# Kernel optimization log

Measured on AMD Instinct MI355X. Metric: run time of the kernel, lower is better.

The kernel has to match this reference:

```python
"""Hybrid decoder trunk: 2 interleaved layers (Jamba / Qwen3-Next style), mixer = layer % 2.

Layer 0: sliding-window (128) grouped-query attention with learned per-head sinks,
         ALiBi distance penalty and per-head QK RMS-norm, in banded 128-query blocks.
Layer 1: HGRN2 gated linear recurrence with state expansion (per-head 128x128 state),
         forget gate with learned layer-dependent lower bound, chunkwise form, output gate.
Every layer: mixer sub-layer then squared-ReLU MLP, each pre-RMSNorm + adaLN shift/scale/gate
from a per-sequence conditioning vector c.

Inputs : x (BATCH, SEQ, D_MODEL) f32, c (BATCH, D_MODEL) f32, plus parameters.
Output : (BATCH, SEQ, D_MODEL)
"""
import math
import jax, jax.numpy as jnp
from jax import lax

D_MODEL = 2048
BATCH = 1
SEQ = 8192
DEPTH = 2

N_MIXERS = 2
N_ATTN = (DEPTH + 1) // 2
N_HGRN = DEPTH // 2

ATTN_HEAD_DIM = 64
ATTN_HEADS = D_MODEL // ATTN_HEAD_DIM
ATTN_KV_HEADS = ATTN_HEADS // 8
ATTN_GROUP = ATTN_HEADS // ATTN_KV_HEADS
WINDOW = 128
BLOCK = 128
ATTN_Q_DIM = ATTN_HEADS * ATTN_HEAD_DIM
ATTN_KV_DIM = ATTN_KV_HEADS * ATTN_HEAD_DIM
ATTN_IN_DIM = ATTN_Q_DIM + 2 * ATTN_KV_DIM
ATTN_SCALE = 1.0 / math.sqrt(ATTN_HEAD_DIM)

HGRN_EXPAND = 128
HGRN_HEADS = D_MODEL // HGRN_EXPAND
HGRN_DK = HGRN_EXPAND
HGRN_DV = D_MODEL // HGRN_HEADS
HGRN_FDIM = HGRN_HEADS * HGRN_DK
HGRN_IDIM = HGRN_HEADS * HGRN_DV
HGRN_IN_DIM = 2 * HGRN_FDIM + 2 * HGRN_IDIM
HGRN_SCALE = 1.0 / math.sqrt(HGRN_DK)
CHUNK = 64

D_FF = 4 * D_MODEL
N_MOD = 6
EPS = 1e-6


def rms_norm(x, gain):
    xf = x.astype(jnp.float32)
    y = xf * lax.rsqrt(jnp.mean(xf * xf, axis=-1, keepdims=True) + EPS)
    return (y * gain.astype(jnp.float32)).astype(x.dtype)


def modulate(h, shift, scale):
    return h * (1.0 + scale[:, None, :]) + shift[:, None, :]


def alibi_slopes(n_heads):
    return jnp.exp2(-8.0 * jnp.arange(1, n_heads + 1, dtype=jnp.float32) / n_heads)


def swa_sink_attention(h, w_in, w_out, q_gain, k_gain, sinks):
    B, T, _ = h.shape
    nb = T // BLOCK
    proj = h @ w_in
    q, k, v = jnp.split(proj, [ATTN_Q_DIM, ATTN_Q_DIM + ATTN_KV_DIM], axis=-1)
    q = rms_norm(q.reshape(B, T, ATTN_HEADS, ATTN_HEAD_DIM), q_gain)
    k = rms_norm(k.reshape(B, T, ATTN_KV_HEADS, ATTN_HEAD_DIM), k_gain)
    v = v.reshape(B, T, ATTN_KV_HEADS, ATTN_HEAD_DIM)
    q = q.reshape(B, nb, BLOCK, ATTN_KV_HEADS, ATTN_GROUP, ATTN_HEAD_DIM)

    def band(a):
        ap = jnp.pad(a, ((0, 0), (BLOCK, 0), (0, 0), (0, 0)))
        ap = ap.reshape(B, nb + 1, BLOCK, ATTN_KV_HEADS, ATTN_HEAD_DIM)
        return jnp.concatenate([ap[:, :-1], ap[:, 1:]], axis=2)

    kb, vb = band(k), band(v)
    logits = jnp.einsum('bnqkgd,bnskd->bnkgqs', q, kb,
                        preferred_element_type=jnp.float32) * ATTN_SCALE

    kpos = jnp.arange(2 * BLOCK)
    dist = (jnp.arange(BLOCK) + BLOCK)[:, None] - kpos[None, :]
    in_band = (dist >= 0) & (dist < WINDOW)
    s_abs = (jnp.arange(nb) * BLOCK - BLOCK)[:, None, None] + kpos[None, None, :]
    valid = in_band[None] & (s_abs >= 0)
    slopes = alibi_slopes(ATTN_HEADS).reshape(ATTN_KV_HEADS, ATTN_GROUP)
    alibi = -slopes[:, :, None, None] * jnp.abs(dist).astype(jnp.float32)
    logits = jnp.where(valid[None, :, None, None], logits + alibi, -jnp.inf)

    sink = jnp.broadcast_to(
        sinks.astype(jnp.float32).reshape(1, 1, ATTN_KV_HEADS, ATTN_GROUP, 1, 1),
        logits.shape[:-1] + (1,))
    probs = jax.nn.softmax(jnp.concatenate([logits, sink], axis=-1), axis=-1)[..., :-1]
    out = jnp.einsum('bnkgqs,bnskd->bnqkgd', probs.astype(vb.dtype), vb)
    return out.reshape(B, T, ATTN_Q_DIM) @ w_out


def hgrn2_mixer(h, w_in, w_out, o_gain, lower_bound):
    B, T, _ = h.shape
    nc = T // CHUNK
    proj = (h @ w_in).astype(jnp.float32)
    q, f, v, g = jnp.split(proj, [HGRN_FDIM, 2 * HGRN_FDIM, 2 * HGRN_FDIM + HGRN_IDIM], axis=-1)
    q = jax.nn.silu(q) * HGRN_SCALE
    forget = lower_bound + (1.0 - lower_bound) * jax.nn.sigmoid(f)
    k = 1.0 - forget
    logf = jnp.log(forget)

    def to_chunks(a, d):
        return a.reshape(B, nc, CHUNK, HGRN_HEADS, d)

    q, k, logf = to_chunks(q, HGRN_DK), to_chunks(k, HGRN_DK), to_chunks(logf, HGRN_DK)
    v = to_chunks(v, HGRN_DV)
    b = jnp.cumsum(logf, axis=2)
    piv = b[:, :, CHUNK // 2 - 1:CHUNK // 2]

    causal = jnp.tril(jnp.ones((CHUNK, CHUNK), dtype=bool))
    a = jnp.einsum('bnchd,bnshd->bnhcs', q * jnp.exp(b - piv), k * jnp.exp(piv - b))
    a = jnp.where(causal, a, 0.0)
    o_intra = jnp.einsum('bnhcs,bnshv->bnchv', a, v)

    b_last = b[:, :, -1]
    upd = jnp.einsum('bnshd,bnshv->nbhdv', k * jnp.exp(b_last[:, :, None] - b), v)
    decay = jnp.exp(b_last).transpose(1, 0, 2, 3)

    def step(state, inp):
        dec, u = inp
        return dec[..., None] * state + u, state

    s0 = jnp.zeros((B, HGRN_HEADS, HGRN_DK, HGRN_DV), jnp.float32)
    _, s_before = lax.scan(step, s0, (decay, upd))
    o_inter = jnp.einsum('bnchd,nbhdv->bnchv', q * jnp.exp(b), s_before)

    o = (o_intra + o_inter).reshape(B, T, HGRN_HEADS, HGRN_DV)
    o = rms_norm(o, o_gain) * jax.nn.silu(g).reshape(B, T, HGRN_HEADS, HGRN_DV)
    return o.reshape(B, T, HGRN_IDIM).astype(h.dtype) @ w_out


def squared_relu_mlp(h, w1, w2):
    a = jax.nn.relu(h @ w1)
    return (a * a) @ w2


def setup_inputs(seed: int = 0) -> dict:
    key = jax.random.key(seed)
    ks = jax.random.split(key, 17)
    nrm = jax.random.normal
    f32 = jnp.float32
    x = nrm(ks[0], (BATCH, SEQ, D_MODEL), f32)
    c = nrm(ks[1], (BATCH, D_MODEL), f32)
    mod_w = nrm(ks[2], (DEPTH, D_MODEL, N_MOD * D_MODEL), f32) * (0.5 * D_MODEL ** -0.5)
    mod_b = nrm(ks[3], (DEPTH, N_MOD * D_MODEL), f32) * 0.02
    norm_mix = 1.0 + 0.05 * nrm(ks[4], (DEPTH, D_MODEL), f32)
    norm_mlp = 1.0 + 0.05 * nrm(ks[5], (DEPTH, D_MODEL), f32)
    attn_w_in = nrm(ks[6], (N_ATTN, D_MODEL, ATTN_IN_DIM), f32) * D_MODEL ** -0.5
    attn_w_out = nrm(ks[7], (N_ATTN, ATTN_Q_DIM, D_MODEL), f32) * ATTN_Q_DIM ** -0.5
    attn_q_gain = 1.0 + 0.05 * nrm(ks[8], (N_ATTN, ATTN_HEAD_DIM), f32)
    attn_k_gain = 1.0 + 0.05 * nrm(ks[9], (N_ATTN, ATTN_HEAD_DIM), f32)
    attn_sinks = nrm(ks[10], (N_ATTN, ATTN_HEADS), f32)
    hgrn_w_in = nrm(ks[11], (N_HGRN, D_MODEL, HGRN_IN_DIM), f32) * D_MODEL ** -0.5
    hgrn_w_out = nrm(ks[12], (N_HGRN, HGRN_IDIM, D_MODEL), f32) * HGRN_IDIM ** -0.5
    hgrn_o_gain = 1.0 + 0.05 * nrm(ks[13], (N_HGRN, HGRN_HEADS, HGRN_DV), f32)
    hgrn_lb_logits = 0.5 * nrm(ks[14], (DEPTH, HGRN_FDIM), f32)
    mlp_w1 = nrm(ks[15], (DEPTH, D_MODEL, D_FF), f32) * D_MODEL ** -0.5
    mlp_w2 = nrm(ks[16], (DEPTH, D_FF, D_MODEL), f32) * D_FF ** -0.5
    return {"x": x, "c": c, "mod_w": mod_w, "mod_b": mod_b,
            "norm_mix": norm_mix, "norm_mlp": norm_mlp,
            "attn_w_in": attn_w_in, "attn_w_out": attn_w_out,
            "attn_q_gain": attn_q_gain, "attn_k_gain": attn_k_gain, "attn_sinks": attn_sinks,
            "hgrn_w_in": hgrn_w_in, "hgrn_w_out": hgrn_w_out, "hgrn_o_gain": hgrn_o_gain,
            "hgrn_lb_logits": hgrn_lb_logits, "mlp_w1": mlp_w1, "mlp_w2": mlp_w2}


def reference(x, c, mod_w, mod_b, norm_mix, norm_mlp, attn_w_in, attn_w_out,
              attn_q_gain, attn_k_gain, attn_sinks, hgrn_w_in, hgrn_w_out, hgrn_o_gain,
              hgrn_lb_logits, mlp_w1, mlp_w2):
    lb_p = jax.nn.softmax(hgrn_lb_logits.astype(jnp.float32), axis=0)
    lower_bounds = jnp.cumsum(lb_p, axis=0) - lb_p[0]
    cond = jax.nn.silu(c)
    for i in range(DEPTH):
        mod = cond @ mod_w[i] + mod_b[i]
        sh1, sc1, g1, sh2, sc2, g2 = jnp.split(mod, N_MOD, axis=-1)
        h = modulate(rms_norm(x, norm_mix[i]), sh1, sc1)
        j = i // N_MIXERS
        if i % N_MIXERS == 0:
            y = swa_sink_attention(h, attn_w_in[j], attn_w_out[j], attn_q_gain[j],
                                   attn_k_gain[j], attn_sinks[j])
        else:
            y = hgrn2_mixer(h, hgrn_w_in[j], hgrn_w_out[j], hgrn_o_gain[j], lower_bounds[i])
        x = x + g1[:, None, :] * y
        h = modulate(rms_norm(x, norm_mlp[i]), sh2, sc2)
        x = x + g2[:, None, :] * squared_relu_mlp(h, mlp_w1[i], mlp_w2[i])
    return x
```

## Files before the change

kernel.hip:

```cpp
#include <hip/hip_runtime.h>
#include <hip/hip_cooperative_groups.h>
#include <cstdio>
#include <cstdint>
#include <cmath>
namespace pg8 {
#define PG8_LAS __attribute__((address_space(3)))
typedef unsigned short bf16_t;
typedef short bf16x8 __attribute__((ext_vector_type(8)));
typedef float f32x4 __attribute__((ext_vector_type(4)));
typedef unsigned u32x4 __attribute__((ext_vector_type(4)));
constexpr int BM = 256, BK = 64, HALF = 128, HTB = HALF * BK * 2  , STAGE_BYTES = 8 * HTB, NXCD = 8, WGM = 8;

__host__ __device__ __forceinline__ int lds_byte(int r, int c) { const int st = (r >> 4) * 2 + (c >> 5), rr = r & 15, cc = c & 31, ob = rr * 64 + cc * 2; return st * 1024 + (ob ^ (((ob >> 9) & 1) << 5)); }
__host__ __device__ __forceinline__ void stage_rc(int b, int& R, int& C) { const int st = b / 1024, sb = b % 1024, swz = sb ^ (((sb >> 9) & 1) << 5); R = (st >> 1) * 16 + swz / 64; C = (st & 1) * 32 + (swz % 64) / 2; }
__host__ __device__ __forceinline__ int perm32(int rho) { const int n = rho >> 4, i = rho & 15; return 8 * (i >> 2) + 4 * n + (i & 3); }

struct Unit { int pm, pn; };
struct Gemm { const bf16_t* A; const bf16_t* Bt; int M, N, K; };

struct StaticOrder {
    int nM, nN, nwg, G, c;
    __host__ __device__ void init(int M, int N, int G_, int c_) { nM = M / BM; nN = N / BM; nwg = nM * nN; G = G_; c = c_; }
    __host__ __device__ bool next(int i, Unit& u) const {
        const long L = (long)i * G + c; if (L >= nwg) return false;
// ... 44 lines not shown
        for (int ai = 0; ai < 2; ++ai)
#pragma unroll
            for (int m = 0; m < 4; ++m) { const size_t off = (size_t)(u.pm * BM + ai * HALF + wr * 64 + m * 16 + fr) * ldc + col0;
#pragma unroll
                for (int bj = 0; bj < 2; ++bj)
#pragma unroll
                    for (int n = 0; n < 2; ++n) { const f32x4 b = *(const f32x4*)(base + off + bj * HALF + n * 16);
                        *(f32x4*)(out + off + bj * HALF + n * 16) = b + gv[bj][n] * acc[ai][bj][m][n]; } }
    }
};
struct EpiHgrn {
    static constexpr bool PERM = true, AFTER_DRAIN = false;
    bf16_t* Qh; bf16_t* LOGF; bf16_t* Vh; bf16_t* Gh; const float* lb; float qscale; const float* bias; const PG8_LAS float* rs; mutable int slot;
    __device__ __forceinline__ void operator()(const f32x4 (&acc)[2][2][4][2], const Unit& u, int wr, int wc, int fr, int fq) const {
        const int type = u.pn >> 3;
        const int row0 = u.pm * BM + wr * 64 + fr, col0 = (u.pn & 7) * BM + wc * 32 + 8 * fq, bcol0 = u.pn * BM + wc * 32 + 8 * fq;
        const PG8_LAS float* rsu = rs + slot * 256 + wr * 64 + fr; ++slot;
        f32x4 bv[2][2];
#pragma unroll
        for (int bj = 0; bj < 2; ++bj) { bv[bj][0] = *(const f32x4*)(bias + bcol0 + bj * HALF); bv[bj][1] = *(const f32x4*)(bias + bcol0 + bj * HALF + 4); }
#pragma unroll
        for (int ai = 0; ai < 2; ++ai)
#pragma unroll
            for (int m = 0; m < 4; ++m) { const size_t roff = (size_t)(row0 + ai * HALF + m * 16) * 2048 + col0; const float rstd = rsu[ai * HALF + m * 16];
#pragma unroll
                for (int bj = 0; bj < 2; ++bj) {
                    f32x4 v0 = acc[ai][bj][m][0] * rstd + bv[bj][0], v1 = acc[ai][bj][m][1] * rstd + bv[bj][1];
                    if (type == 1) {
                        const f32x4 l0 = *(const f32x4*)(lb + col0 + bj * HALF), l1 = *(const f32x4*)(lb + col0 + bj * HALF + 4);
#pragma unroll
                        for (int e = 0; e < 4; ++e) {
                            const float s0 = fast_rcp(1.0f + __expf(-v0[e])), s1 = fast_rcp(1.0f + __expf(-v1[e]));
                            v0[e] = __logf(l0[e] + (1.0f - l0[e]) * s0); v1[e] = __logf(l1[e] + (1.0f - l1[e]) * s1); }
                        u32x4 w; w.x = cvt_pk_bf16(v0[0], v0[1]); w.y = cvt_pk_bf16(v0[2], v0[3]); w.z = cvt_pk_bf16(v1[0], v1[1]); w.w = cvt_pk_bf16(v1[2], v1[3]);
                        *(u32x4*)(LOGF + roff + bj * HALF) = w;
                    } else {
                        if (type == 0) {
#pragma unroll
                            for (int e = 0; e < 4; ++e) { v0[e] = silu_f(v0[e]) * qscale; v1[e] = silu_f(v1[e]) * qscale; }
                        } else if (type == 3) {
#pragma unroll
                            for (int e = 0; e < 4; ++e) { v0[e] = silu_f(v0[e]); v1[e] = silu_f(v1[e]); }
                        }
                        u32x4 w; w.x = cvt_pk_bf16(v0[0], v0[1]); w.y = cvt_pk_bf16(v0[2], v0[3]); w.z = cvt_pk_bf16(v1[0], v1[1]); w.w = cvt_pk_bf16(v1[2], v1[3]);
                        if (type == 0) *(u32x4*)(Qh + roff + bj * HALF) = w;
                        else if (type == 2) *(u32x4*)(Vh + roff + bj * HALF) = w;
                        else *(u32x4*)(Gh + roff + bj * HALF) = w;
                    } } }
    }
};

template <bool BASE_BF16> struct EpiResidN {
    static constexpr bool PERM = true, AFTER_DRAIN = false;
    const void* base; bf16_t* out; const float* gate; int ldc; const float* ngain; const float* nscale; bf16_t* An; float* part;
    __device__ __forceinline__ void operator()(const f32x4 (&acc)[2][2][4][2], const Unit& u, int wr, int wc, int fr, int fq) const {
        const int col0 = u.pn * BM + wc * 32 + 8 * fq;
        f32x4 gv[2][2], wv[2][2];
#pragma unroll
        for (int bj = 0; bj < 2; ++bj)
#pragma unroll
            for (int n = 0; n < 2; ++n) { gv[bj][n] = *(const f32x4*)(gate + col0 + bj * HALF + n * 4);
                const f32x4 g = *(const f32x4*)(ngain + col0 + bj * HALF + n * 4), s = *(const f32x4*)(nscale + col0 + bj * HALF + n * 4); wv[bj][n] = g * (s + 1.0f); }
#pragma unroll
        for (int ai = 0; ai < 2; ++ai)
#pragma unroll
            for (int m = 0; m < 4; ++m) { const int row = u.pm * BM + ai * HALF + wr * 64 + m * 16 + fr; const size_t off = (size_t)row * ldc + col0; float ss = 0.f;
#pragma unroll
                for (int bj = 0; bj < 2; ++bj) { f32x4 b0, b1;
                    if (BASE_BF16) { const u32x4 bb = *(const u32x4*)((const bf16_t*)base + off + bj * HALF);
                        b0 = (f32x4){__uint_as_float(bb.x << 16), __uint_as_float(bb.x & 0xffff0000u), __uint_as_float(bb.y << 16), __uint_as_float(bb.y & 0xffff0000u)};
                        b1 = (f32x4){__uint_as_float(bb.z << 16), __uint_as_float(bb.z & 0xffff0000u), __uint_as_float(bb.w << 16), __uint_as_float(bb.w & 0xffff0000u)}; }
                    else { b0 = *(const f32x4*)((const float*)base + off + bj * HALF); b1 = *(const f32x4*)((const float*)base + off + bj * HALF + 4); }
                    const f32x4 o0 = b0 + gv[bj][0] * acc[ai][bj][m][0], o1 = b1 + gv[bj][1] * acc[ai][bj][m][1];
                    u32x4 ob; ob.x = cvt_pk_bf16(o0[0], o0[1]); ob.y = cvt_pk_bf16(o0[2], o0[3]); ob.z = cvt_pk_bf16(o1[0], o1[1]); ob.w = cvt_pk_bf16(o1[2], o1[3]);
                    *(u32x4*)(out + off + bj * HALF) = ob;
                    ss += ((o0[0] * o0[0] + o0[1] * o0[1]) + (o0[2] * o0[2] + o0[3] * o0[3])) + ((o1[0] * o1[0] + o1[1] * o1[1]) + (o1[2] * o1[2] + o1[3] * o1[3]));
                    const f32x4 y0 = o0 * wv[bj][0], y1 = o1 * wv[bj][1];
                    u32x4 w; w.x = cvt_pk_bf16(y0[0], y0[1]); w.y = cvt_pk_bf16(y0[2], y0[3]); w.z = cvt_pk_bf16(y1[0], y1[1]); w.w = cvt_pk_bf16(y1[2], y1[3]);
                    *(u32x4*)(An + off + bj * HALF) = w; }
                ss += __shfl_xor(ss, 16); ss += __shfl_xor(ss, 32);
                if (fq == 0) part[(size_t)row * 32 + u.pn * 4 + wc] = ss; }
    }
};
struct EpiResidF {
    static constexpr bool PERM = true, AFTER_DRAIN = false;
    const bf16_t* base; float* out; const float* gate; int ldc;
    __device__ __forceinline__ void operator()(const f32x4 (&acc)[2][2][4][2], const Unit& u, int wr, int wc, int fr, int fq) const {
        const int col0 = u.pn * BM + wc * 32 + 8 * fq;
        f32x4 gv[2][2];
#pragma unroll
        for (int bj = 0; bj < 2; ++bj)
#pragma unroll
            for (int n = 0; n < 2; ++n) gv[bj][n] = *(const f32x4*)(gate + col0 + bj * HALF + n * 4);
#pragma unroll
        for (int ai = 0; ai < 2; ++ai)
#pragma unroll
            for (int m = 0; m < 4; ++m) { const size_t off = (size_t)(u.pm * BM + ai * HALF + wr * 64 + m * 16 + fr) * ldc + col0;
#pragma unroll
                for (int bj = 0; bj < 2; ++bj) { const u32x4 bb = *(const u32x4*)(base + off + bj * HALF);
                    const f32x4 b0 = {__uint_as_float(bb.x << 16), __uint_as_float(bb.x & 0xffff0000u), __uint_as_float(bb.y << 16), __uint_as_float(bb.y & 0xffff0000u)};
                    const f32x4 b1 = {__uint_as_float(bb.z << 16), __uint_as_float(bb.z & 0xffff0000u), __uint_as_float(bb.w << 16), __uint_as_float(bb.w & 0xffff0000u)};
                    *(f32x4*)(out + off + bj * HALF) = b0 + gv[bj][0] * acc[ai][bj][m][0]; *(f32x4*)(out + off + bj * HALF + 4) = b1 + gv[bj][1] * acc[ai][bj][m][1]; } }
    }
};
template <int ACT> struct EpiStoreN {
    static constexpr bool PERM = true, AFTER_DRAIN = false;
    bf16_t* O; int ldc; const float* bias; const PG8_LAS float* rs; mutable int slot;
    __device__ __forceinline__ void operator()(const f32x4 (&acc)[2][2][4][2], const Unit& u, int wr, int wc, int fr, int fq) const {
        const int row0 = u.pm * BM + wr * 64 + fr, col0 = u.pn * BM + wc * 32 + 8 * fq;
        const PG8_LAS float* rsu = rs + slot * 256 + wr * 64 + fr; ++slot;
        f32x4 bv[2][2];
#pragma unroll
        for (int bj = 0; bj < 2; ++bj) { bv[bj][0] = *(const f32x4*)(bias + col0 + bj * HALF); bv[bj][1] = *(const f32x4*)(bias + col0 + bj * HALF + 4); }
#pragma unroll
        for (int ai = 0; ai < 2; ++ai)
#pragma unroll
            for (int m = 0; m < 4; ++m) { bf16_t* rowp = O + (size_t)(row0 + ai * HALF + m * 16) * ldc + col0; const float rstd = rsu[ai * HALF + m * 16];
#pragma unroll
                for (int bj = 0; bj < 2; ++bj) {
                    f32x4 v0 = acc[ai][bj][m][0] * rstd + bv[bj][0], v1 = acc[ai][bj][m][1] * rstd + bv[bj][1];
                    if (ACT == 2) {
#pragma unroll
                        for (int e = 0; e < 4; ++e) { const float a = fmaxf(v0[e], 0.f), b = fmaxf(v1[e], 0.f); v0[e] = a * a; v1[e] = b * b; } }
                    u32x4 w; w.x = cvt_pk_bf16(v0[0], v0[1]); w.y = cvt_pk_bf16(v0[2], v0[3]); w.z = cvt_pk_bf16(v1[0], v1[1]); w.w = cvt_pk_bf16(v1[2], v1[3]);
                    *(u32x4*)(rowp + bj * HALF) = w; } }
    }
};
template <class Epi, class Sched, bool ALIGN_EPI = false, bool SP2 = false>
__device__ __forceinline__ void gemm_phase(PG8_LAS unsigned char* lds, const Gemm g, const Sched& S, const Epi& E) {
    const int tid = opaque_tid(), wid = __builtin_amdgcn_readfirstlane(tid >> 6), lane = tid & 63, wr = wid >> 2, wc = wid & 3, fr = lane & 15, fq = lane >> 4;
    const int K = g.K, nt = K / BK;
    unsigned voffA[2], voffB[2];
// ... 120 lines not shown
typedef float f32x2 __attribute__((ext_vector_type(2)));
typedef unsigned u32x4 __attribute__((ext_vector_type(4)));
typedef unsigned u32x2 __attribute__((ext_vector_type(2)));
using pg8::cvt_pk_bf16;

constexpr int T = 8192, D = 2048, DFF = 8192, NQKV = 2560;
constexpr int LDS_BYTES = 147456;
constexpr float EPS = 1e-6f;
constexpr size_t MiB = 1u << 20;
constexpr size_t WS_MOD = 0;
constexpr size_t WS_LB = 128 * 1024;
constexpr size_t WS_BIAS = 512 * 1024;
constexpr size_t WS_PART = 1 * MiB;
constexpr int RS_OFF = 131072;
constexpr size_t WS_BAR = 256 * 1024, BAR_BYTES = 16384;
constexpr int MODCNT_WORD = 3600;
constexpr int MISC_OFF = LDS_BYTES - 64;
constexpr size_t WS_WT_AIN = 2 * MiB, WS_WT_AOUT = 12 * MiB, WS_WT_HIN = 20 * MiB, WS_WT_HOUT = 52 * MiB;
constexpr size_t WS_WT_W1 = 60 * MiB  , WS_WT_W2 = 124 * MiB  ;
constexpr size_t WS_H = 188 * MiB, WS_QKV = 220 * MiB, WS_ATT = 260 * MiB, WS_XA = 292 * MiB, WS_ACT = 356 * MiB;
constexpr size_t WS_QH = 484 * MiB, WS_LOGF = 516 * MiB, WS_VH = 580 * MiB, WS_GH = 220 * MiB, WS_US = 612 * MiB, WS_SS = 676 * MiB, WS_DEC = 740 * MiB, WS_END = 741 * MiB;

__device__ __forceinline__ float bflo(unsigned u) { return __uint_as_float(u << 16); }
__device__ __forceinline__ float bfhi(unsigned u) { return __uint_as_float(u & 0xffff0000u); }
__device__ __forceinline__ float bf2f(bf16_t u) { return __uint_as_float((unsigned)u << 16); }
__device__ __forceinline__ float wave_sum(float v) {
#pragma unroll
    for (int o = 1; o < 64; o <<= 1) v += __shfl_xor(v, o);
    return v;
}
__device__ __forceinline__ f32x4 mfma16(bf16x8 a, bf16x8 b, f32x4 c) { return __builtin_amdgcn_mfma_f32_16x16x32_bf16(a, b, c, 0, 0, 0); }
__device__ __forceinline__ bf16x8 as_bf16x8(u32x4 v) { return __builtin_bit_cast(bf16x8, v); }

struct Params {
    const float* x; const float* c; const float* mod_w; const float* mod_b; const float* norm_mix; const float* norm_mlp;
    const float* attn_w_in; const float* attn_w_out; const float* attn_q_gain; const float* attn_k_gain; const float* attn_sinks;
    const float* hgrn_w_in; const float* hgrn_w_out; const float* hgrn_o_gain; const float* hgrn_lb_logits; const float* mlp_w1; const float* mlp_w2;
    float* out; unsigned char* ws;
};

__device__ __forceinline__ void p0_transpose_item(const float* W, int K, int N, bf16_t* WT, LAS float* scr, int item, int lane) {
    const int nblk = N / 32, kb = item / nblk, nb = item % nblk, k0 = 64 * kb, n0 = 32 * nb;
#pragma unroll 8
    for (int i = 0; i < 32; ++i) { const int kk = 2 * i + (lane >> 5); scr[kk * 33 + (lane & 31)] = W[(size_t)(k0 + kk) * N + n0 + (lane & 31)]; }
    asm volatile("s_waitcnt lgkmcnt(0)" ::: "memory");
    const int c = lane & 7;
#pragma unroll
    for (int j = 0; j < 4; ++j) { const int n = (lane >> 3) + 8 * j; const LAS float* s = scr + (8 * c) * 33 + n;
        u32x4 o; o.x = cvt_pk_bf16(s[0 * 33], s[1 * 33]); o.y = cvt_pk_bf16(s[2 * 33], s[3 * 33]); o.z = cvt_pk_bf16(s[4 * 33], s[5 * 33]); o.w = cvt_pk_bf16(s[6 * 33], s[7 * 33]);
        *(u32x4*)(WT + (size_t)(n0 + n) * K + k0 + 8 * c) = o; }
    asm volatile("s_waitcnt lgkmcnt(0)" ::: "memory");
}

__device__ __forceinline__ void prologue_phase(LAS unsigned char* lds, const Params& p) {
    const int tid = pg8::opaque_tid(), lane = tid & 63, wave = tid >> 6;
    float* MOD = (float*)(p.ws + WS_MOD); float* LB = (float*)(p.ws + WS_LB);
    for (int i = blockIdx.x * 512 + tid; i < 2048; i += gridDim.x * 512) { const float l0 = p.hgrn_lb_logits[i], l1 = p.hgrn_lb_logits[2048 + i]; LB[i] = 1.0f / (1.0f + expf(l0 - l1)); }
    {
        LAS float* cond = (LAS float*)lds; LAS f32x4* red = (LAS f32x4*)(lds + 8192);
        for (int i = tid; i < 2048; i += 512) { const float c = p.c[i]; cond[i] = c / (1.0f + expf(-c)); }
        __syncthreads();
        for (int slice = blockIdx.x; slice < 256; slice += gridDim.x) {
            const int layer = slice >> 7, col0 = (slice & 127) * 96, cgp = tid % 24, kr = tid / 24;
            f32x4 acc = {0.f, 0.f, 0.f, 0.f};
            if (kr < 21) {
                const float* W = p.mod_w + (size_t)layer * 2048 * 12288 + col0 + 4 * cgp;
#pragma unroll 4
                for (int k = kr; k < 2048; k += 21) { const f32x4 w = __builtin_nontemporal_load((const f32x4*)(W + (size_t)k * 12288)); acc += w * cond[k]; }
                red[kr * 24 + cgp] = acc;
            }
            __syncthreads();
            if (tid < 96) { float s = p.mod_b[layer * 12288 + col0 + tid];
                for (int r = 0; r < 21; ++r) s += ((LAS float*)red)[r * 96 + tid];
                MOD[layer * 12288 + col0 + tid] = s; }
            __syncthreads();
        }
    }
    asm volatile("s_waitcnt vmcnt(0)" ::: "memory");
    __syncthreads();
    if (tid == 0) { __builtin_amdgcn_fence(__ATOMIC_RELEASE, "agent"); asm volatile("s_waitcnt vmcnt(0)" ::: "memory");
        (void)__hip_atomic_fetch_add((unsigned*)(p.ws + WS_BAR) + MODCNT_WORD, 1u, __ATOMIC_RELAXED, __HIP_MEMORY_SCOPE_AGENT); }
    {
        LAS float* scr = (LAS float*)(lds + wave * 16384);
        const int gw = blockIdx.x * 8 + wave, NGW = gridDim.x * 8;
        constexpr int I_AIN = (D / 64) * (NQKV / 32), I_SQ = (D / 64) * (D / 32), I_BIG = (D / 64) * (DFF / 32);
        constexpr int NITEMS = I_AIN + 2 * I_SQ + 5 * I_BIG;
        for (int it = gw; it < NITEMS; it += NGW) {
            int r = it;
            if (r < I_AIN) { p0_transpose_item(p.attn_w_in, D, NQKV, (bf16_t*)(p.ws + WS_WT_AIN), scr, r, lane); continue; } r -= I_AIN;
            if (r < I_SQ) { p0_transpose_item(p.attn_w_out, D, D, (bf16_t*)(p.ws + WS_WT_AOUT), scr, r, lane); continue; } r -= I_SQ;
            if (r < I_SQ) { p0_transpose_item(p.hgrn_w_out, D, D, (bf16_t*)(p.ws + WS_WT_HOUT), scr, r, lane); continue; } r -= I_SQ;
            if (r < I_BIG) { p0_transpose_item(p.hgrn_w_in, D, DFF, (bf16_t*)(p.ws + WS_WT_HIN), scr, r, lane); continue; } r -= I_BIG;
            if (r < I_BIG) { p0_transpose_item(p.mlp_w1, D, DFF, (bf16_t*)(p.ws + WS_WT_W1), scr, r, lane); continue; } r -= I_BIG;
            if (r < I_BIG) { p0_transpose_item(p.mlp_w1 + (size_t)D * DFF, D, DFF, (bf16_t*)(p.ws + WS_WT_W1 + 32 * MiB), scr, r, lane); continue; } r -= I_BIG;
            if (r < I_BIG) { p0_transpose_item(p.mlp_w2, DFF, D, (bf16_t*)(p.ws + WS_WT_W2), scr, r, lane); continue; } r -= I_BIG;
            p0_transpose_item(p.mlp_w2 + (size_t)D * DFF, DFF, D, (bf16_t*)(p.ws + WS_WT_W2 + 32 * MiB), scr, r, lane);
        }
    }
}

__device__ __forceinline__ void norm_phase(LAS unsigned char* lds, const float* xin, const float* gain, const float* sh, const float* sc, bf16_t* out) {
    const int tid = pg8::opaque_tid(), lane = tid & 63, wave = tid >> 6;
    LAS float* Av = (LAS float*)lds; LAS float* Bv = (LAS float*)(lds + 8192);
    for (int i = tid; i < 2048; i += 512) { Av[i] = gain[i] * (1.0f + sc[i]); Bv[i] = sh[i]; }
    __syncthreads();
    const int gw = blockIdx.x * 8 + wave, NGW = gridDim.x * 8;
    for (int m = gw; m < T; m += 2 * NGW) {
        const int m2 = m + NGW < T ? m + NGW : m;
        const f32x4* xr = (const f32x4*)(xin + (size_t)m * D) + lane; const f32x4* xr2 = (const f32x4*)(xin + (size_t)m2 * D) + lane;
        f32x4 v[8], v2[8]; float s = 0.f, s2 = 0.f;
#pragma unroll
        for (int j = 0; j < 8; ++j) { v[j] = xr[64 * j]; v2[j] = xr2[64 * j]; }
#pragma unroll
        for (int j = 0; j < 8; ++j) { s += (v[j].x * v[j].x + v[j].y * v[j].y) + (v[j].z * v[j].z + v[j].w * v[j].w); s2 += (v2[j].x * v2[j].x + v2[j].y * v2[j].y) + (v2[j].z * v2[j].z + v2[j].w * v2[j].w); }
        const float rstd = rsqrtf(wave_sum(s) * (1.0f / D) + EPS), rstd2 = rsqrtf(wave_sum(s2) * (1.0f / D) + EPS);
        u32x2* o8 = (u32x2*)(out + (size_t)m * D) + lane; u32x2* o82 = (u32x2*)(out + (size_t)m2 * D) + lane;
#pragma unroll
        for (int j = 0; j < 8; ++j) { const f32x4 a = ((LAS f32x4*)Av)[lane + 64 * j], b = ((LAS f32x4*)Bv)[lane + 64 * j];
            const f32x4 y = v[j] * rstd * a + b, y2 = v2[j] * rstd2 * a + b; u32x2 w, w2; w.x = cvt_pk_bf16(y.x, y.y); w.y = cvt_pk_bf16(y.z, y.w); w2.x = cvt_pk_bf16(y2.x, y2.y); w2.y = cvt_pk_bf16(y2.z, y2.w);
            o8[64 * j] = w; if (m2 != m) o82[64 * j] = w2; }
    }
    __syncthreads();
}


__device__ __forceinline__ void rstd_prepare(LAS float* rs, const float* part, const pg8::StaticOrder& S) {
    const int tid = pg8::opaque_tid(), j = tid >> 7, r0 = (tid & 127) * 2; pg8::Unit u;
    if (S.next(j, u)) {
#pragma unroll
        for (int rr = 0; rr < 2; ++rr) { const f32x4* pp = (const f32x4*)(part + (size_t)(u.pm * 256 + r0 + rr) * 32); float s = 0.f;
#pragma unroll
            for (int i = 0; i < 8; ++i) { const f32x4 v = pp[i]; s += (v.x + v.y) + (v.z + v.w); }
            rs[j * 256 + r0 + rr] = rsqrtf(s * (1.0f / D) + EPS); }
    }
    __syncthreads();
}
__device__ __forceinline__ void bias_gemv(const float* sh, const bf16_t* WT, float* bias, int nrows, int wave_id, int nwaves) {
    const int lane = pg8::opaque_tid() & 63;
    float shv[32];
#pragma unroll
    for (int i = 0; i < 4; ++i)
#pragma unroll
        for (int e = 0; e < 8; ++e) shv[8 * i + e] = sh[(lane + 64 * i) * 8 + e];
    for (int row = wave_id; row < nrows; row += 4 * nwaves) {
        u32x4 v[4][4];
#pragma unroll
        for (int q = 0; q < 4; ++q) { const int rq = row + q * nwaves < nrows ? row + q * nwaves : row; const u32x4* pr = (const u32x4*)(WT + (size_t)rq * D) + lane;
#pragma unroll
            for (int i = 0; i < 4; ++i) v[q][i] = pr[64 * i]; }
#pragma unroll
        for (int q = 0; q < 4; ++q) { float a = 0.f;
#pragma unroll
            for (int i = 0; i < 4; ++i)
#pragma unroll
                for (int e = 0; e < 4; ++e) a += bflo(v[q][i][e]) * shv[8 * i + 2 * e] + bfhi(v[q][i][e]) * shv[8 * i + 2 * e + 1];
            a = wave_sum(a);
            if (lane == 0 && row + q * nwaves < nrows) bias[row + q * nwaves] = a; }
    }
}

__device__ __forceinline__ void attn_phase(LAS unsigned char* lds, const bf16_t* QKV, const float* qg, const float* kg, const float* sinks, bf16_t* ATT) {
    constexpr int LDQ = NQKV, KST = 72, VST = 280;
    LAS bf16_t* Ks = (LAS bf16_t*)lds;
    LAS bf16_t* Vt = (LAS bf16_t*)(lds + 272 * KST * 2);
    const int tid = pg8::opaque_tid(), lane = tid & 63, wid = tid >> 6, fr = lane & 15, fq = lane >> 4;
    for (int unit = blockIdx.x; unit < 256; unit += gridDim.x) {
        const int kvh = unit & 3, nb = unit >> 2;
        u32x4 q0n, q1n;
        { const u32x4* qp = (const u32x4*)(QKV + (size_t)(nb * 128 + fr) * LDQ + (kvh * 8 + wid) * 64 + 8 * fq); q0n = qp[0]; q1n = qp[4]; }
        {
            const int kp = tid >> 1, half = tid & 1, s_abs = (nb - 1) * 128 + kp;
            u32x4 kr[4], vr[4];
#pragma unroll
            for (int i = 0; i < 4; ++i) { kr[i] = (u32x4){0u, 0u, 0u, 0u}; vr[i] = (u32x4){0u, 0u, 0u, 0u}; }
            if (s_abs >= 0) {
                const u32x4* kptr = (const u32x4*)(QKV + (size_t)s_abs * LDQ + 2048 + kvh * 64 + half * 32);
                const u32x4* vptr = (const u32x4*)(QKV + (size_t)s_abs * LDQ + 2304 + kvh * 64 + half * 32);
#pragma unroll
                for (int i = 0; i < 4; ++i) { kr[i] = kptr[i]; vr[i] = vptr[i]; }
            }
            float ss = 0.f;
#pragma unroll
            for (int i = 0; i < 4; ++i)
#pragma unroll
                for (int e = 0; e < 4; ++e) { const float a = bflo(kr[i][e]), b = bfhi(kr[i][e]); ss += a * a + b * b; }
            ss += __shfl_xor(ss, 1);
            const float rstd = rsqrtf(ss * (1.0f / 64.0f) + EPS);
#pragma unroll
            for (int i = 0; i < 4; ++i) { u32x4 w;
#pragma unroll
                for (int e = 0; e < 4; ++e) { const int d = half * 32 + i * 8 + e * 2; w[e] = cvt_pk_bf16(bflo(kr[i][e]) * rstd * kg[d], bfhi(kr[i][e]) * rstd * kg[d + 1]); }
                *(LAS u32x4*)(Ks + kp * KST + half * 32 + i * 8) = w; }
#pragma unroll
            for (int i = 0; i < 4; ++i)
#pragma unroll
                for (int e = 0; e < 4; ++e) { const int d = half * 32 + i * 8 + e * 2;
// ... 342 lines not shown
        for (unsigned j = 0; j < 16; ++j) { const unsigned c = xb_ld(&bar[XB_XCNT(j)]); sum += c; cnt += (c > 0u) ? 1u : 0u; mine = (j == x) ? c : mine; }
        if (sum == G) break;
        __builtin_amdgcn_s_sleep(1);
        if ((++sp & 255u) == 0u) { if (xb_ld(&bar[XB_TMO])) break; if (sp > XB_SPIN_CAP) { atomicAdd(&bar[XB_TMO], 1u); break; } }
    }
    nloc = mine > 0u ? mine : 1u; nx = cnt > 0u ? cnt : 1u;
}

__device__ __forceinline__ void xcd_barrier(const XcdBarrier& b) {
    asm volatile("s_waitcnt vmcnt(0)" ::: "memory");
    __syncthreads();
    if (threadIdx.x == 0) {
        unsigned* bar = b.bar;
        __builtin_amdgcn_s_waitcnt(0);
        unsigned nloc = b.st[0], nx = b.st[1];
        if (nloc == 0u) { xcd_barrier_complete(bar, b.x, nloc, nx); b.st[0] = nloc; b.st[1] = nx; }
        const unsigned old = xb_add(&bar[XB_XSUB(b.x)], 1u);
        const unsigned gen = old / nloc;
        if (old + 1u == (gen + 1u) * nloc) {
            __builtin_amdgcn_fence(__ATOMIC_RELEASE, "agent");
            asm volatile("s_waitcnt vmcnt(0)" ::: "memory");
            const unsigned og = xb_add(&bar[XB_TOP], 1u);
            const unsigned tg = og / nx;
            if (og + 1u == (tg + 1u) * nx) xb_add(&bar[XB_TOPGEN], 1u);
            else XB_SPIN(xb_ld(&bar[XB_TOPGEN]) == tg, bar);
            __builtin_amdgcn_fence(__ATOMIC_ACQUIRE, "agent");
            xb_add(&bar[XB_XGEN(b.x)], 1u);
            asm volatile("s_waitcnt vmcnt(0)" ::: "memory");
        } else {
            XB_SPIN(xb_ld(&bar[XB_XGEN(b.x)]) == gen, bar);
            __builtin_amdgcn_fence(__ATOMIC_ACQUIRE, "agent");
            asm volatile("s_waitcnt vmcnt(0)" ::: "memory");
        }
    }
    __syncthreads();
}

__global__ void __launch_bounds__(512, 2) fwd_megakernel(Params p) {
    extern __shared__ __attribute__((aligned(16))) unsigned char lds_raw[];
    LAS unsigned char* lds = (LAS unsigned char*)lds_raw;
    cg::grid_group grid = cg::this_grid();
    unsigned char* ws = p.ws;
    const float* MOD = (const float*)(ws + WS_MOD);
    bf16_t* H = (bf16_t*)(ws + WS_H); bf16_t* QKV = (bf16_t*)(ws + WS_QKV); bf16_t* ATT = (bf16_t*)(ws + WS_ATT); bf16_t* XA = (bf16_t*)(ws + WS_XA);   bf16_t* ACT = (bf16_t*)(ws + WS_ACT);
    bf16_t* QH = (bf16_t*)(ws + WS_QH); bf16_t* LOGF = (bf16_t*)(ws + WS_LOGF); bf16_t* VH = (bf16_t*)(ws + WS_VH); bf16_t* GH = (bf16_t*)(ws + WS_GH); bf16_t* US = (bf16_t*)(ws + WS_US); bf16_t* SS = (bf16_t*)(ws + WS_SS); float* DEC = (float*)(ws + WS_DEC);
    const int G = gridDim.x, bx = blockIdx.x;

    if (threadIdx.x < 16) ((LAS unsigned*)(lds + MISC_OFF))[threadIdx.x] = 0u;
    __syncthreads();
    const XcdBarrier bar = xcd_barrier_post((unsigned*)(ws + WS_BAR), (volatile LAS unsigned*)(lds + MISC_OFF));
#define CG_SYNC() do { asm volatile("s_waitcnt vmcnt(0) lgkmcnt(0)" ::: "memory"); grid.sync(); __builtin_amdgcn_fence(__ATOMIC_ACQUIRE, "agent"); asm volatile("s_waitcnt vmcnt(0)" ::: "memory"); __syncthreads(); } while (0)
#define GRID_SYNC() xcd_barrier(bar)
    prologue_phase(lds, p);
    {
        __syncthreads();
        if (threadIdx.x == 0) { unsigned* cnt = (unsigned*)(ws + WS_BAR) + MODCNT_WORD; unsigned sp = 0;
            while (__hip_atomic_load(cnt, __ATOMIC_RELAXED, __HIP_MEMORY_SCOPE_AGENT) < (unsigned)G) { __builtin_amdgcn_s_sleep(2); if (++sp > (1u << 22)) break; }
            __builtin_amdgcn_fence(__ATOMIC_ACQUIRE, "agent"); asm volatile("s_waitcnt vmcnt(0)" ::: "memory"); }
        __syncthreads();
    }
    norm_phase(lds, p.x, p.norm_mix, MOD, MOD + D, H);
    if (p.ws == nullptr) CG_SYNC();
    GRID_SYNC();
#define GEMM_PHASE(EpiT, Aptr, WToff, Nn, Kk, ...) do { pg8::Gemm g{Aptr, (const bf16_t*)(ws + (WToff)), T, Nn, Kk}; pg8::StaticOrder S; S.init(T, Nn, G, bx); \
        EpiT E{__VA_ARGS__}; pg8::gemm_phase<EpiT, pg8::StaticOrder, true, true>(lds, g, S, E); } while (0)
    float* BIAS = (float*)(ws + WS_BIAS); float* PART = (float*)(ws + WS_PART); LAS float* RS = (LAS float*)(lds + RS_OFF);
    GEMM_PHASE(pg8::EpiStore<0>, H, WS_WT_AIN, NQKV, D, QKV, NQKV);
    {
        const int busy2 = (T / 256) * (NQKV / 256) - G; const bool split = busy2 > 0 && busy2 < G;
        if (!split || bx >= busy2) {
            const int wv = (split ? bx - busy2 : bx) * 8 + (pg8::opaque_tid() >> 6), nw = (split ? G - busy2 : G) * 8;
            bias_gemv(MOD + 3 * D, (const bf16_t*)(ws + WS_WT_W1), BIAS, DFF, wv, nw);
            bias_gemv(MOD + 12288, (const bf16_t*)(ws + WS_WT_HIN), BIAS + DFF, DFF, wv, nw);
            bias_gemv(MOD + 12288 + 3 * D, (const bf16_t*)(ws + WS_WT_W1 + 32 * MiB), BIAS + 2 * DFF, DFF, wv, nw);
        }
    }
    GRID_SYNC();
    attn_phase(lds, QKV, p.attn_q_gain, p.attn_k_gain, p.attn_sinks, ATT);
    GRID_SYNC();
    GEMM_PHASE(pg8::EpiResidN<false>, ATT, WS_WT_AOUT, D, D, p.x, XA, MOD + 2 * D, D, p.norm_mlp, MOD + 4 * D, H, PART);
    GRID_SYNC();
#define GEMM_PHASE_N(EpiT, Aptr, WToff, ...) do { pg8::Gemm g{Aptr, (const bf16_t*)(ws + (WToff)), T, DFF, D}; pg8::StaticOrder S; S.init(T, DFF, G, bx); rstd_prepare(RS, PART, S); \
        EpiT E{__VA_ARGS__}; pg8::gemm_phase<EpiT, pg8::StaticOrder, true, true>(lds, g, S, E); } while (0)
    GEMM_PHASE_N(pg8::EpiStoreN<2>, H, WS_WT_W1, ACT, DFF, BIAS, RS, 0);
    GRID_SYNC();
    GEMM_PHASE(pg8::EpiResidN<true>, ACT, WS_WT_W2, D, DFF, XA, XA, MOD + 5 * D, D, p.norm_mix + D, MOD + 12288 + D, H, PART);
    GRID_SYNC();
    GEMM_PHASE_N(pg8::EpiHgrn, H, WS_WT_HIN, QH, LOGF, VH, GH, (const float*)(ws + WS_LB), 0.08838834764831845f, BIAS + DFF, RS, 0);
    GRID_SYNC();
    hgrn_h1(lds, LOGF, VH, US, DEC);
    GRID_SYNC();
    hgrn_h2(US, SS, DEC);
    GRID_SYNC();
    hgrn_h3(lds, LOGF, QH, VH, GH, SS, p.hgrn_o_gain, ATT);
    GRID_SYNC();
    GEMM_PHASE(pg8::EpiResidN<true>, ATT, WS_WT_HOUT, D, D, XA, XA, MOD + 12288 + 2 * D, D, p.norm_mlp + D, MOD + 12288 + 4 * D, H, PART);
    GRID_SYNC();
    GEMM_PHASE_N(pg8::EpiStoreN<2>, H, WS_WT_W1 + 32 * MiB, ACT, DFF, BIAS + 2 * DFF, RS, 0);
    GRID_SYNC();
    GEMM_PHASE(pg8::EpiResidF, ACT, WS_WT_W2 + 32 * MiB, D, DFF, XA, p.out, MOD + 12288 + 5 * D, D);
}

extern "C" void kernel_launch(void* const* d_in, const int* in_sizes, int n_in, void* d_out, int out_size, void* d_ws, size_t ws_size, hipStream_t stream) {
    static int grid = 0;
    if (grid == 0) {
        if (n_in != 17 || out_size != T * D || ws_size < WS_END) { fprintf(stderr, "kernel_launch: unexpected shapes (n_in %d out %d ws %zu, need %zu)\n", n_in, out_size, ws_size, (size_t)WS_END); grid = -1; return; }
        int dev = 0, cus = 0, per_cu = 0;
        (void)hipGetDevice(&dev);
        (void)hipDeviceGetAttribute(&cus, hipDeviceAttributeMultiprocessorCount, dev);
        (void)hipFuncSetAttribute((const void*)fwd_megakernel, hipFuncAttributeMaxDynamicSharedMemorySize, LDS_BYTES);
        (void)hipOccupancyMaxActiveBlocksPerMultiprocessor(&per_cu, (const void*)fwd_megakernel, 512, LDS_BYTES);
        if (per_cu < 1) { fprintf(stderr, "kernel_launch: occupancy query says %d blocks per CU\n", per_cu); per_cu = 1; }
        grid = cus * per_cu;
        if (grid != 256) { fprintf(stderr, "kernel_launch: built for a 256-workgroup grid (got %d)\n", grid); grid = -1; return; }
    }
    if (grid < 0) return;
    Params p{};
    p.x = (const float*)d_in[0]; p.c = (const float*)d_in[1]; p.mod_w = (const float*)d_in[2]; p.mod_b = (const float*)d_in[3];
    p.norm_mix = (const float*)d_in[4]; p.norm_mlp = (const float*)d_in[5]; p.attn_w_in = (const float*)d_in[6]; p.attn_w_out = (const float*)d_in[7];
    p.attn_q_gain = (const float*)d_in[8]; p.attn_k_gain = (const float*)d_in[9]; p.attn_sinks = (const float*)d_in[10];
    p.hgrn_w_in = (const float*)d_in[11]; p.hgrn_w_out = (const float*)d_in[12]; p.hgrn_o_gain = (const float*)d_in[13]; p.hgrn_lb_logits = (const float*)d_in[14];
    p.mlp_w1 = (const float*)d_in[15]; p.mlp_w2 = (const float*)d_in[16];
    p.out = (float*)d_out; p.ws = (unsigned char*)d_ws;
    (void)hipMemsetAsync((char*)d_ws + WS_BAR, 0, BAR_BYTES, stream);
    void* args[] = {&p};
    hipError_t e = hipLaunchCooperativeKernel((const void*)fwd_megakernel, dim3(grid), dim3(512), args, LDS_BYTES, stream);
    if (e != hipSuccess) fprintf(stderr, "kernel_launch: cooperative launch failed: %s (grid %d)\n", hipGetErrorString(e), grid);
}
```

Measured before the change: 1.689 ms.

## Fold RMSNorm gain and adaLN scale into transposed weights, feed residual directly

The per-column norm gain times (1+scale) is now folded into the bf16 transposed weight rows of mlp_w1 and hgrn_w_in during the prologue. The bias gemv divides the shift by that factor to stay consistent. The residual epilogue no longer writes a separately scaled normalized activation H, and the following GEMMs read the bf16 residual XA directly, with row rstd still applied from the partial sums. This removes one bf16 activation write per residual epilogue. In exchange the prologue must wait for the modulation vectors before transposing the large weights, which serializes part of it. Dividing by gain*(1+scale) also risks numerical trouble if that factor is near zero.

```diff
diff --git a/kernel.hip b/kernel.hip
--- a/kernel.hip
+++ b/kernel.hip
@@ -120,15 +120,14 @@
 
 template <bool BASE_BF16> struct EpiResidN {
     static constexpr bool PERM = true, AFTER_DRAIN = false;
-    const void* base; bf16_t* out; const float* gate; int ldc; const float* ngain; const float* nscale; bf16_t* An; float* part;
+    const void* base; bf16_t* out; const float* gate; int ldc; float* part;
     __device__ __forceinline__ void operator()(const f32x4 (&acc)[2][2][4][2], const Unit& u, int wr, int wc, int fr, int fq) const {
         const int col0 = u.pn * BM + wc * 32 + 8 * fq;
-        f32x4 gv[2][2], wv[2][2];
+        f32x4 gv[2][2];
 #pragma unroll
         for (int bj = 0; bj < 2; ++bj)
 #pragma unroll
-            for (int n = 0; n < 2; ++n) { gv[bj][n] = *(const f32x4*)(gate + col0 + bj * HALF + n * 4);
-                const f32x4 g = *(const f32x4*)(ngain + col0 + bj * HALF + n * 4), s = *(const f32x4*)(nscale + col0 + bj * HALF + n * 4); wv[bj][n] = g * (s + 1.0f); }
+            for (int n = 0; n < 2; ++n) gv[bj][n] = *(const f32x4*)(gate + col0 + bj * HALF + n * 4);
 #pragma unroll
         for (int ai = 0; ai < 2; ++ai)
 #pragma unroll
@@ -143,9 +142,7 @@
                     u32x4 ob; ob.x = cvt_pk_bf16(o0[0], o0[1]); ob.y = cvt_pk_bf16(o0[2], o0[3]); ob.z = cvt_pk_bf16(o1[0], o1[1]); ob.w = cvt_pk_bf16(o1[2], o1[3]);
                     *(u32x4*)(out + off + bj * HALF) = ob;
                     ss += ((o0[0] * o0[0] + o0[1] * o0[1]) + (o0[2] * o0[2] + o0[3] * o0[3])) + ((o1[0] * o1[0] + o1[1] * o1[1]) + (o1[2] * o1[2] + o1[3] * o1[3]));
-                    const f32x4 y0 = o0 * wv[bj][0], y1 = o1 * wv[bj][1];
-                    u32x4 w; w.x = cvt_pk_bf16(y0[0], y0[1]); w.y = cvt_pk_bf16(y0[2], y0[3]); w.z = cvt_pk_bf16(y1[0], y1[1]); w.w = cvt_pk_bf16(y1[2], y1[3]);
-                    *(u32x4*)(An + off + bj * HALF) = w; }
+                    }
                 ss += __shfl_xor(ss, 16); ss += __shfl_xor(ss, 32);
                 if (fq == 0) part[(size_t)row * 32 + u.pn * 4 + wc] = ss; }
     }
@@ -372,6 +369,19 @@
     asm volatile("s_waitcnt lgkmcnt(0)" ::: "memory");
 }
 
+__device__ __forceinline__ void p0_transpose_item_scaled(const float* W, int K, int N, bf16_t* WT, LAS float* scr, int item, int lane, const float* gain, const float* sc) {
+    const int nblk = N / 32, kb = item / nblk, nb = item % nblk, k0 = 64 * kb, n0 = 32 * nb;
+#pragma unroll 8
+    for (int i = 0; i < 32; ++i) { const int kk = 2 * i + (lane >> 5); scr[kk * 33 + (lane & 31)] = W[(size_t)(k0 + kk) * N + n0 + (lane & 31)] * (gain[k0 + kk] * (1.0f + sc[k0 + kk])); }
+    asm volatile("s_waitcnt lgkmcnt(0)" ::: "memory");
+    const int c = lane & 7;
+#pragma unroll
+    for (int j = 0; j < 4; ++j) { const int n = (lane >> 3) + 8 * j; const LAS float* s = scr + (8 * c) * 33 + n;
+        u32x4 o; o.x = cvt_pk_bf16(s[0 * 33], s[1 * 33]); o.y = cvt_pk_bf16(s[2 * 33], s[3 * 33]); o.z = cvt_pk_bf16(s[4 * 33], s[5 * 33]); o.w = cvt_pk_bf16(s[6 * 33], s[7 * 33]);
+        *(u32x4*)(WT + (size_t)(n0 + n) * K + k0 + 8 * c) = o; }
+    asm volatile("s_waitcnt lgkmcnt(0)" ::: "memory");
+}
+
 __device__ __forceinline__ void prologue_phase(LAS unsigned char* lds, const Params& p) {
     const int tid = pg8::opaque_tid(), lane = tid & 63, wave = tid >> 6;
     float* MOD = (float*)(p.ws + WS_MOD); float* LB = (float*)(p.ws + WS_LB);
@@ -400,23 +410,37 @@
     __syncthreads();
     if (tid == 0) { __builtin_amdgcn_fence(__ATOMIC_RELEASE, "agent"); asm volatile("s_waitcnt vmcnt(0)" ::: "memory");
         (void)__hip_atomic_fetch_add((unsigned*)(p.ws + WS_BAR) + MODCNT_WORD, 1u, __ATOMIC_RELAXED, __HIP_MEMORY_SCOPE_AGENT); }
+    LAS float* scr = (LAS float*)(lds + wave * 16384);
+    const int gw = blockIdx.x * 8 + wave, NGW = gridDim.x * 8;
+    constexpr int I_AIN = (D / 64) * (NQKV / 32), I_SQ = (D / 64) * (D / 32), I_BIG = (D / 64) * (DFF / 32);
     {
-        LAS float* scr = (LAS float*)(lds + wave * 16384);
-        const int gw = blockIdx.x * 8 + wave, NGW = gridDim.x * 8;
-        constexpr int I_AIN = (D / 64) * (NQKV / 32), I_SQ = (D / 64) * (D / 32), I_BIG = (D / 64) * (DFF / 32);
-        constexpr int NITEMS = I_AIN + 2 * I_SQ + 5 * I_BIG;
+        constexpr int NITEMS = I_AIN + 2 * I_SQ + 2 * I_BIG;
         for (int it = gw; it < NITEMS; it += NGW) {
             int r = it;
             if (r < I_AIN) { p0_transpose_item(p.attn_w_in, D, NQKV, (bf16_t*)(p.ws + WS_WT_AIN), scr, r, lane); continue; } r -= I_AIN;
             if (r < I_SQ) { p0_transpose_item(p.attn_w_out, D, D, (bf16_t*)(p.ws + WS_WT_AOUT), scr, r, lane); continue; } r -= I_SQ;
             if (r < I_SQ) { p0_transpose_item(p.hgrn_w_out, D, D, (bf16_t*)(p.ws + WS_WT_HOUT), scr, r, lane); continue; } r -= I_SQ;
-            if (r < I_BIG) { p0_transpose_item(p.hgrn_w_in, D, DFF, (bf16_t*)(p.ws + WS_WT_HIN), scr, r, lane); continue; } r -= I_BIG;
-            if (r < I_BIG) { p0_transpose_item(p.mlp_w1, D, DFF, (bf16_t*)(p.ws + WS_WT_W1), scr, r, lane); continue; } r -= I_BIG;
-            if (r < I_BIG) { p0_transpose_item(p.mlp_w1 + (size_t)D * DFF, D, DFF, (bf16_t*)(p.ws + WS_WT_W1 + 32 * MiB), scr, r, lane); continue; } r -= I_BIG;
             if (r < I_BIG) { p0_transpose_item(p.mlp_w2, DFF, D, (bf16_t*)(p.ws + WS_WT_W2), scr, r, lane); continue; } r -= I_BIG;
             p0_transpose_item(p.mlp_w2 + (size_t)D * DFF, DFF, D, (bf16_t*)(p.ws + WS_WT_W2 + 32 * MiB), scr, r, lane);
         }
     }
+    {
+        __syncthreads();
+        if (tid == 0) { unsigned* cnt = (unsigned*)(p.ws + WS_BAR) + MODCNT_WORD; unsigned sp = 0;
+            while (__hip_atomic_load(cnt, __ATOMIC_RELAXED, __HIP_MEMORY_SCOPE_AGENT) < gridDim.x) { __builtin_amdgcn_s_sleep(2); if (++sp > (1u << 22)) break; }
+            __builtin_amdgcn_fence(__ATOMIC_ACQUIRE, "agent"); asm volatile("s_waitcnt vmcnt(0)" ::: "memory"); }
+        __syncthreads();
+    }
+    {
+        const float* MODc = (const float*)(p.ws + WS_MOD);
+        for (int it = gw; it < 3 * I_BIG; it += NGW) {
+            int r = it;
+            if (r < I_BIG) { p0_transpose_item_scaled(p.mlp_w1, D, DFF, (bf16_t*)(p.ws + WS_WT_W1), scr, r, lane, p.norm_mlp, MODc + 4 * D); continue; } r -= I_BIG;
+            if (r < I_BIG) { p0_transpose_item_scaled(p.hgrn_w_in, D, DFF, (bf16_t*)(p.ws + WS_WT_HIN), scr, r, lane, p.norm_mix + D, MODc + 12288 + D); continue; } r -= I_BIG;
+            p0_transpose_item_scaled(p.mlp_w1 + (size_t)D * DFF, D, DFF, (bf16_t*)(p.ws + WS_WT_W1 + 32 * MiB), scr, r, lane, p.norm_mlp + D, MODc + 12288 + 4 * D);
+        }
+    }
+    __syncthreads();
 }
 
 __device__ __forceinline__ void norm_phase(LAS unsigned char* lds, const float* xin, const float* gain, const float* sh, const float* sc, bf16_t* out) {
@@ -455,13 +479,13 @@
     }
     __syncthreads();
 }
-__device__ __forceinline__ void bias_gemv(const float* sh, const bf16_t* WT, float* bias, int nrows, int wave_id, int nwaves) {
+__device__ __forceinline__ void bias_gemv(const float* sh, const float* gain, const float* sc, const bf16_t* WT, float* bias, int nrows, int wave_id, int nwaves) {
     const int lane = pg8::opaque_tid() & 63;
     float shv[32];
 #pragma unroll
     for (int i = 0; i < 4; ++i)
 #pragma unroll
-        for (int e = 0; e < 8; ++e) shv[8 * i + e] = sh[(lane + 64 * i) * 8 + e];
+        for (int e = 0; e < 8; ++e) { const int k = (lane + 64 * i) * 8 + e; shv[8 * i + e] = sh[k] / (gain[k] * (1.0f + sc[k])); }
     for (int row = wave_id; row < nrows; row += 4 * nwaves) {
         u32x4 v[4][4];
 #pragma unroll
@@ -910,13 +934,6 @@
 #define CG_SYNC() do { asm volatile("s_waitcnt vmcnt(0) lgkmcnt(0)" ::: "memory"); grid.sync(); __builtin_amdgcn_fence(__ATOMIC_ACQUIRE, "agent"); asm volatile("s_waitcnt vmcnt(0)" ::: "memory"); __syncthreads(); } while (0)
 #define GRID_SYNC() xcd_barrier(bar)
     prologue_phase(lds, p);
-    {
-        __syncthreads();
-        if (threadIdx.x == 0) { unsigned* cnt = (unsigned*)(ws + WS_BAR) + MODCNT_WORD; unsigned sp = 0;
-            while (__hip_atomic_load(cnt, __ATOMIC_RELAXED, __HIP_MEMORY_SCOPE_AGENT) < (unsigned)G) { __builtin_amdgcn_s_sleep(2); if (++sp > (1u << 22)) break; }
-            __builtin_amdgcn_fence(__ATOMIC_ACQUIRE, "agent"); asm volatile("s_waitcnt vmcnt(0)" ::: "memory"); }
-        __syncthreads();
-    }
     norm_phase(lds, p.x, p.norm_mix, MOD, MOD + D, H);
     if (p.ws == nullptr) CG_SYNC();
     GRID_SYNC();
@@ -928,23 +945,23 @@
         const int busy2 = (T / 256) * (NQKV / 256) - G; const bool split = busy2 > 0 && busy2 < G;
         if (!split || bx >= busy2) {
             const int wv = (split ? bx - busy2 : bx) * 8 + (pg8::opaque_tid() >> 6), nw = (split ? G - busy2 : G) * 8;
-            bias_gemv(MOD + 3 * D, (const bf16_t*)(ws + WS_WT_W1), BIAS, DFF, wv, nw);
-            bias_gemv(MOD + 12288, (const bf16_t*)(ws + WS_WT_HIN), BIAS + DFF, DFF, wv, nw);
-            bias_gemv(MOD + 12288 + 3 * D, (const bf16_t*)(ws + WS_WT_W1 + 32 * MiB), BIAS + 2 * DFF, DFF, wv, nw);
+            bias_gemv(MOD + 3 * D, p.norm_mlp, MOD + 4 * D, (const bf16_t*)(ws + WS_WT_W1), BIAS, DFF, wv, nw);
+            bias_gemv(MOD + 12288, p.norm_mix + D, MOD + 12288 + D, (const bf16_t*)(ws + WS_WT_HIN), BIAS + DFF, DFF, wv, nw);
+            bias_gemv(MOD + 12288 + 3 * D, p.norm_mlp + D, MOD + 12288 + 4 * D, (const bf16_t*)(ws + WS_WT_W1 + 32 * MiB), BIAS + 2 * DFF, DFF, wv, nw);
         }
     }
     GRID_SYNC();
     attn_phase(lds, QKV, p.attn_q_gain, p.attn_k_gain, p.attn_sinks, ATT);
     GRID_SYNC();
-    GEMM_PHASE(pg8::EpiResidN<false>, ATT, WS_WT_AOUT, D, D, p.x, XA, MOD + 2 * D, D, p.norm_mlp, MOD + 4 * D, H, PART);
+    GEMM_PHASE(pg8::EpiResidN<false>, ATT, WS_WT_AOUT, D, D, p.x, XA, MOD + 2 * D, D, PART);
     GRID_SYNC();
 #define GEMM_PHASE_N(EpiT, Aptr, WToff, ...) do { pg8::Gemm g{Aptr, (const bf16_t*)(ws + (WToff)), T, DFF, D}; pg8::StaticOrder S; S.init(T, DFF, G, bx); rstd_prepare(RS, PART, S); \
         EpiT E{__VA_ARGS__}; pg8::gemm_phase<EpiT, pg8::StaticOrder, true, true>(lds, g, S, E); } while (0)
-    GEMM_PHASE_N(pg8::EpiStoreN<2>, H, WS_WT_W1, ACT, DFF, BIAS, RS, 0);
-    GRID_SYNC();
-    GEMM_PHASE(pg8::EpiResidN<true>, ACT, WS_WT_W2, D, DFF, XA, XA, MOD + 5 * D, D, p.norm_mix + D, MOD + 12288 + D, H, PART);
-    GRID_SYNC();
-    GEMM_PHASE_N(pg8::EpiHgrn, H, WS_WT_HIN, QH, LOGF, VH, GH, (const float*)(ws + WS_LB), 0.08838834764831845f, BIAS + DFF, RS, 0);
+    GEMM_PHASE_N(pg8::EpiStoreN<2>, XA, WS_WT_W1, ACT, DFF, BIAS, RS, 0);
+    GRID_SYNC();
+    GEMM_PHASE(pg8::EpiResidN<true>, ACT, WS_WT_W2, D, DFF, XA, XA, MOD + 5 * D, D, PART);
+    GRID_SYNC();
+    GEMM_PHASE_N(pg8::EpiHgrn, XA, WS_WT_HIN, QH, LOGF, VH, GH, (const float*)(ws + WS_LB), 0.08838834764831845f, BIAS + DFF, RS, 0);
     GRID_SYNC();
     hgrn_h1(lds, LOGF, VH, US, DEC);
     GRID_SYNC();
@@ -952,9 +969,9 @@
     GRID_SYNC();
     hgrn_h3(lds, LOGF, QH, VH, GH, SS, p.hgrn_o_gain, ATT);
     GRID_SYNC();
-    GEMM_PHASE(pg8::EpiResidN<true>, ATT, WS_WT_HOUT, D, D, XA, XA, MOD + 12288 + 2 * D, D, p.norm_mlp + D, MOD + 12288 + 4 * D, H, PART);
-    GRID_SYNC();
-    GEMM_PHASE_N(pg8::EpiStoreN<2>, H, WS_WT_W1 + 32 * MiB, ACT, DFF, BIAS + 2 * DFF, RS, 0);
+    GEMM_PHASE(pg8::EpiResidN<true>, ATT, WS_WT_HOUT, D, D, XA, XA, MOD + 12288 + 2 * D, D, PART);
+    GRID_SYNC();
+    GEMM_PHASE_N(pg8::EpiStoreN<2>, XA, WS_WT_W1 + 32 * MiB, ACT, DFF, BIAS + 2 * DFF, RS, 0);
     GRID_SYNC();
     GEMM_PHASE(pg8::EpiResidF, ACT, WS_WT_W2 + 32 * MiB, D, DFF, XA, p.out, MOD + 12288 + 5 * D, D);
 }
```

After: 1.650 ms (median of 2 runs). -2.3%, faster.
